# Kernel tuning notes

Hardware: AMD Instinct MI355X
Metric: run time of the kernel (lower is better)

The kernel has to match this reference:

```python
"""Hybrid decoder trunk: DEPTH pre-RMSNorm residual layers, each = (parallel gated token-mixer block) + (conv-gated MLP), followed by a final RMSNorm.

Token-mixer block (Griffin-style parallel merge): h = RMSNorm(x); one combined input projection h @ w_in whose columns are partitioned into
  [gated-DeltaNet q|k|v (short-conv'd), decay logits, beta logits, output gate | Conformer GLU input | memory cross-attn queries | 3 branch gates].
  branch A: gated DeltaNet (causal short conv on q/k/v, L2-normed q/k, per-head decay, chunked delta rule, per-head gated RMSNorm) -> D_MODEL
  branch B: Conformer conv module (GLU -> causal depthwise conv w=31 -> LayerNorm -> swish -> pointwise) -> D_MODEL
  branch C: 4-head cross-attention into mem (B, 256, D_MODEL) -> D_MODEL
  merged = sum_i sigmoid(gate_i) * y_i (per channel), x += merged @ w_o.
Channel mixer: x += W_down(silu(causal_dwconv3(W_g h)) * W_v h), h = RMSNorm(x).

Inputs: x (BATCH, SEQ, D_MODEL), mem (BATCH, 256, D_MODEL), per-layer parameters stacked on a leading DEPTH axis.
Output: (BATCH, SEQ, D_MODEL).
"""
import math
import jax, jax.numpy as jnp
from jax import lax

D_MODEL = 1024
BATCH = 4
SEQ = 4096
DEPTH = 2

MEM_LEN = 256
EPS = 1e-6
GDN_HEADS = 4
GDN_DK = 128
GDN_DV = 128
GDN_CONV = 4
GDN_CHUNK = 64
QK_A = GDN_HEADS * GDN_DK
V_A = GDN_HEADS * GDN_DV
QKV_A = 2 * QK_A + V_A
CONV_CH = 512
CONV_K = 31
XA_HEADS = 4
XA_DH = 128
XA_W = XA_HEADS * XA_DH
N_BRANCH = 3
FFN_DIM = 2816
FFN_CONV = 3
IN_DIM = QKV_A + GDN_HEADS + GDN_HEADS + V_A + 2 * CONV_CH + XA_W + N_BRANCH * D_MODEL


def _split_points():
    p0 = QKV_A
    p1 = p0 + GDN_HEADS
    p2 = p1 + GDN_HEADS
    p3 = p2 + V_A
    p4 = p3 + 2 * CONV_CH
    p5 = p4 + XA_W
    return [p0, p1, p2, p3, p4, p5]


def rmsnorm(x, w):
    xf = x.astype(jnp.float32)
    y = xf * lax.rsqrt(jnp.mean(xf * xf, axis=-1, keepdims=True) + EPS)
    return (y * w.astype(jnp.float32)).astype(x.dtype)


def layernorm(x, w, b):
    xf = x.astype(jnp.float32)
    mu = jnp.mean(xf, axis=-1, keepdims=True)
    var = jnp.mean(jnp.square(xf - mu), axis=-1, keepdims=True)
    y = (xf - mu) * lax.rsqrt(var + EPS)
    return (y * w.astype(jnp.float32) + b.astype(jnp.float32)).astype(x.dtype)


def causal_dwconv(x, w):
    K, C = w.shape
    return lax.conv_general_dilated(
        x, w[:, None, :].astype(x.dtype), window_strides=(1,), padding=[(K - 1, 0)],
        dimension_numbers=('NWC', 'WIO', 'NWC'), feature_group_count=C)


def l2norm(x):
    xf = x.astype(jnp.float32)
    return xf * lax.rsqrt(jnp.sum(xf * xf, axis=-1, keepdims=True) + EPS)


def gated_delta_rule(q, k, v, g, beta):
    """Chunked gated delta rule. q,k: (B,S,H,dk) L2-normed; v: (B,S,H,dv);
    g: (B,S,H) per-step log decay (<= 0); beta: (B,S,H) in (0,1). Returns (B,S,H,dv) float32.
    S_t = exp(g_t) S_{t-1} (I - beta_t k_t k_t^T) + beta_t k_t v_t^T ; o_t = S_t^T q_t / sqrt(dk)."""
    Bn, Sn, H, dk = q.shape
    dv = v.shape[-1]
    C = GDN_CHUNK
    N = Sn // C
    f32 = jnp.float32

    def chunk(t):
        t = t.astype(f32).reshape((Bn, N, C, H) + t.shape[3:])
        return jnp.swapaxes(t, 2, 3)

    q = chunk(q) * (dk ** -0.5)
    k = chunk(k)
    v = chunk(v)
    beta = chunk(beta)
    g = jnp.cumsum(chunk(g), axis=-1)
    idx = jnp.arange(C)
    causal = idx[:, None] >= idx[None, :]
    strict = idx[:, None] > idx[None, :]
    decay = jnp.exp(jnp.where(causal, g[..., :, None] - g[..., None, :], -jnp.inf))
    kb = k * beta[..., None]
    A = jnp.where(strict, jnp.einsum('bnhid,bnhjd->bnhij', kb, k) * decay, 0.0)
    eye = jnp.eye(C, dtype=f32)
    T = lax.linalg.triangular_solve(eye + A, jnp.broadcast_to(eye, A.shape), left_side=True, lower=True)
    u = jnp.einsum('bnhij,bnhje->bnhie', T, v * beta[..., None])
    w = jnp.einsum('bnhij,bnhjd->bnhid', T, kb * jnp.exp(g)[..., None])
    qk = jnp.where(causal, jnp.einsum('bnhid,bnhjd->bnhij', q, k) * decay, 0.0)
    q_dec = q * jnp.exp(g)[..., None]
    g_last = g[..., -1]
    k_dec = k * jnp.exp(g_last[..., None] - g)[..., None]

    def step(state, inp):
        qd_c, kd_c, u_c, w_c, qk_c, gl_c = inp
        v_new = u_c - jnp.einsum('bhcd,bhde->bhce', w_c, state)
        o = jnp.einsum('bhcd,bhde->bhce', qd_c, state) + jnp.einsum('bhij,bhje->bhie', qk_c, v_new)
        state = state * jnp.exp(gl_c)[..., None, None] + jnp.einsum('bhcd,bhce->bhde', kd_c, v_new)
        return state, o

    xs = tuple(jnp.moveaxis(t, 1, 0) for t in (q_dec, k_dec, u, w, qk, g_last))
    s0 = jnp.zeros((Bn, H, dk, dv), f32)
    _, o = lax.scan(step, s0, xs)
    return jnp.transpose(o, (1, 0, 3, 2, 4)).reshape(Bn, Sn, H, dv)


def setup_inputs(seed: int = 0) -> dict:
    key = jax.random.key(seed)
    ks = jax.random.split(key, 32)
    f32 = jnp.float32
    L = DEPTH

    def nrm(k, shape, fan_in):
        return jax.random.normal(k, shape, f32) * (fan_in ** -0.5)

    def gain(k, shape):
        return 1.0 + 0.02 * jax.random.normal(k, shape, f32)

    def bias(k, shape):
        return 0.02 * jax.random.normal(k, shape, f32)

    dt = jnp.exp(jax.random.uniform(ks[5], (L, GDN_HEADS), f32, math.log(1e-3), math.log(1e-1)))
    return {
        'x': jax.random.normal(ks[0], (BATCH, SEQ, D_MODEL), f32),
        'mem': jax.random.normal(ks[1], (BATCH, MEM_LEN, D_MODEL), f32),
        'norm_mix': gain(ks[2], (L, D_MODEL)),
        'w_in': nrm(ks[3], (L, D_MODEL, IN_DIM), D_MODEL),
        'gdn_conv_w': nrm(ks[4], (L, GDN_CONV, QKV_A), GDN_CONV),
        'gdn_dt_bias': dt + jnp.log(-jnp.expm1(-dt)),
        'gdn_a_log': jnp.log(jax.random.uniform(ks[6], (L, GDN_HEADS), f32, 1.0, 16.0)),
        'gdn_norm': gain(ks[7], (L, GDN_DV)),
        'w_gdn_out': nrm(ks[8], (L, V_A, D_MODEL), V_A),
        'cc_glu_b': bias(ks[9], (L, 2 * CONV_CH)),
        'cc_dw_w': nrm(ks[10], (L, CONV_K, CONV_CH), CONV_K),
        'cc_dw_b': bias(ks[11], (L, CONV_CH)),
        'cc_ln_w': gain(ks[12], (L, CONV_CH)),
        'cc_ln_b': bias(ks[13], (L, CONV_CH)),
        'w_cc_out': nrm(ks[14], (L, CONV_CH, D_MODEL), CONV_CH),
        'mem_norm': gain(ks[15], (L, D_MODEL)),
        'w_mem_kv': nrm(ks[16], (L, D_MODEL, 2 * XA_W), D_MODEL),
        'w_xa_out': nrm(ks[17], (L, XA_W, D_MODEL), XA_W),
        'gate_b': bias(ks[18], (L, N_BRANCH * D_MODEL)),
        'w_o': nrm(ks[19], (L, D_MODEL, D_MODEL), D_MODEL),
        'norm_ffn': gain(ks[20], (L, D_MODEL)),
        'w_up': nrm(ks[21], (L, D_MODEL, 2 * FFN_DIM), D_MODEL),
        'ffn_dw_w': nrm(ks[22], (L, FFN_CONV, FFN_DIM), FFN_CONV),
        'ffn_dw_b': bias(ks[23], (L, FFN_DIM)),
        'w_down': nrm(ks[24], (L, FFN_DIM, D_MODEL), FFN_DIM),
        'norm_final': gain(ks[25], (D_MODEL,)),
    }


def reference(x, mem, norm_mix, w_in, gdn_conv_w, gdn_dt_bias, gdn_a_log, gdn_norm, w_gdn_out,
              cc_glu_b, cc_dw_w, cc_dw_b, cc_ln_w, cc_ln_b, w_cc_out,
              mem_norm, w_mem_kv, w_xa_out, gate_b, w_o,
              norm_ffn, w_up, ffn_dw_w, ffn_dw_b, w_down, norm_final):
    Bn, Sn, D = x.shape
    Mn = mem.shape[1]
    dt = x.dtype
    f32 = jnp.float32
    for l in range(DEPTH):
        h = rmsnorm(x, norm_mix[l])
        proj = h @ w_in[l]
        qkv_a, a_a, b_a, z_a, glu_in, q_c, gate_logits = jnp.split(proj, _split_points(), axis=-1)

        qkv_a = jax.nn.silu(causal_dwconv(qkv_a, gdn_conv_w[l]))
        q_a, k_a, v_a = jnp.split(qkv_a, [QK_A, 2 * QK_A], axis=-1)
        q_a = l2norm(q_a.reshape(Bn, Sn, GDN_HEADS, GDN_DK))
        k_a = l2norm(k_a.reshape(Bn, Sn, GDN_HEADS, GDN_DK))
        v_a = v_a.reshape(Bn, Sn, GDN_HEADS, GDN_DV)
        g_a = -jnp.exp(gdn_a_log[l].astype(f32)) * jax.nn.softplus(a_a.astype(f32) + gdn_dt_bias[l].astype(f32))
        beta_a = jax.nn.sigmoid(b_a.astype(f32))
        o_a = gated_delta_rule(q_a, k_a, v_a, g_a, beta_a).astype(dt)
        o_a = rmsnorm(o_a, gdn_norm[l]) * jax.nn.silu(z_a.reshape(Bn, Sn, GDN_HEADS, GDN_DV))
        y_a = o_a.reshape(Bn, Sn, V_A) @ w_gdn_out[l]

        glu = glu_in + cc_glu_b[l]
        u = glu[..., :CONV_CH] * jax.nn.sigmoid(glu[..., CONV_CH:])
        u = causal_dwconv(u, cc_dw_w[l]) + cc_dw_b[l]
        u = jax.nn.silu(layernorm(u, cc_ln_w[l], cc_ln_b[l]))
        y_b = u @ w_cc_out[l]

        kv_m = rmsnorm(mem, mem_norm[l]) @ w_mem_kv[l]
        k_m = kv_m[..., :XA_W].reshape(Bn, Mn, XA_HEADS, XA_DH)
        v_m = kv_m[..., XA_W:].reshape(Bn, Mn, XA_HEADS, XA_DH)
        q_m = q_c.reshape(Bn, Sn, XA_HEADS, XA_DH)
        s = jnp.einsum('bshd,bmhd->bhsm', q_m, k_m).astype(f32) * (XA_DH ** -0.5)
        p = jax.nn.softmax(s, axis=-1).astype(dt)
        o_c = jnp.einsum('bhsm,bmhd->bshd', p, v_m).reshape(Bn, Sn, XA_W)
        y_c = o_c @ w_xa_out[l]

        gates = jax.nn.sigmoid((gate_logits + gate_b[l]).astype(f32)).astype(dt).reshape(Bn, Sn, N_BRANCH, D)
        merged = gates[..., 0, :] * y_a + gates[..., 1, :] * y_b + gates[..., 2, :] * y_c
        x = x + merged @ w_o[l]

        h = rmsnorm(x, norm_ffn[l])
        up = h @ w_up[l]
        g_f = causal_dwconv(up[..., :FFN_DIM], ffn_dw_w[l]) + ffn_dw_b[l]
        x = x + (jax.nn.silu(g_f) * up[..., FFN_DIM:]) @ w_down[l]
    return rmsnorm(x, norm_final)
```

## Files before the change

kernel.hip:

```cpp
#include <hip/hip_runtime.h>
#include <cstdio>
#include <cstdint>

typedef unsigned short bf16;
#define DI __device__ __forceinline__

constexpr int D = 1024, BATCH = 4, SEQ = 4096, M = BATCH * SEQ, DEPTH = 2, MEM = 256;
constexpr int IN_DIM = 6664, FF = 2816;
constexpr float EPS = 1e-6f;

DI float bf2f(bf16 v) { return __uint_as_float(((unsigned)v) << 16); }
DI bf16 f2bf(float f) { unsigned u = __float_as_uint(f); u += 0x7fffu + ((u >> 16) & 1u); return (bf16)(u >> 16); }
DI float sigm(float x) { return 1.f / (1.f + expf(-x)); }
DI float silu(float x) { return x * sigm(x); }
DI float wave_sum(float v) {
#pragma unroll
    for (int o = 1; o < 64; o <<= 1) v += __shfl_xor(v, o);
    return v;
}

__global__ void __launch_bounds__(256) k_rowprep(const float* __restrict__ x, bf16* __restrict__ xb, float* __restrict__ rowss, int rows) {
    const int row = blockIdx.x * 4 + (threadIdx.x >> 6), lane = threadIdx.x & 63;
    if (row >= rows) return;
    const float4* xr = (const float4*)(x + (size_t)row * D);
// ... 1093 lines not shown
            S0 = S0 * egl; S1 = S1 * egl; S2 = S2 * egl; S3 = S3 * egl;
            bf16x8 vb[4];
            vb[0] = pack8(v0, 0); vb[1] = pack8(v0, 1); vb[2] = pack8(v1, 0); vb[3] = pack8(v1, 1);
#pragma unroll
            for (int kk = 0; kk < 4; ++kk) {
                if (kk < 3) LD_B(fc[(kk + 1) & 1], kk + 1);
                o0 = MFMA32(fc[kk & 1][0], vb[kk], o0); o1 = MFMA32(fc[kk & 1][1], vb[kk], o1);
                S0 = MFMA32(fc[kk & 1][2], vb[kk], S0); S1 = MFMA32(fc[kk & 1][3], vb[kk], S1); S2 = MFMA32(fc[kk & 1][4], vb[kk], S2); S3 = MFMA32(fc[kk & 1][5], vb[kk], S3); }
#undef LD_B
            __builtin_amdgcn_sched_group_barrier(0x100, 6, 0);
#pragma unroll
            for (int kk = 0; kk < 3; ++kk) { __builtin_amdgcn_sched_group_barrier(0x100, 6, 0); __builtin_amdgcn_sched_group_barrier(0x008, 6, 0); }
            __builtin_amdgcn_sched_group_barrier(0x008, 6, 0);
            BAR_L();
#pragma unroll
            for (int i = 0; i < 16; ++i) { const int c = (i & 3) + 8 * (i >> 2) + 4 * hh;
                OB[c * 128 + 32 * sl + r] = o0[i]; OB[(32 + c) * 128 + 32 * sl + r] = o1[i]; }
            BAR_L();
            }
        }
    } else if (wave < 6) {
        const int hw = wave - 4;
#define SCAN_DMA(n_) do { const unsigned char* src_ = g0 + (size_t)(n_) * GDNI_UNIT + lane * 16; LAS unsigned char* dst_ = lds + ((n_) & 1) * OPB; \
            _Pragma("unroll") for (int k_ = 0; k_ < 28; ++k_) __builtin_amdgcn_global_load_lds((const unsigned*)(src_ + (k_ * 2 + hw) * 1024), (LAS unsigned*)(dst_ + (k_ * 2 + hw) * 1024), 16, 0, 0); } while (0)
#define SCAN_POLL(n_) do { if (hw == 0 && (n_) < 64) { const unsigned* fl_ = (const unsigned*)(ws + WS_FLAG) + (bh * 64 + (n_)) * 16; unsigned sp_ = 0; \
                while ((unsigned)__builtin_amdgcn_readfirstlane(__hip_atomic_load(fl_, __ATOMIC_RELAXED, __HIP_MEMORY_SCOPE_AGENT)) < (unsigned)(l + 1)) { __builtin_amdgcn_s_sleep(2); if (++sp_ > (1u << 22)) break; } } } while (0)
#define SCAN_FENCE() do { if (hw == 0) { __builtin_amdgcn_fence(__ATOMIC_ACQUIRE, "agent"); asm volatile("s_waitcnt vmcnt(0)" ::: "memory"); } } while (0)
        SCAN_POLL(0); SCAN_POLL(1); SCAN_POLL(2); SCAN_POLL(3); SCAN_POLL(4); SCAN_POLL(5); SCAN_FENCE();
        BAR_ALL();
        SCAN_DMA(0);
        BAR_ALL();
#pragma unroll 1
        for (int n = 0; n < 64; ++n) {
            if (n + 1 < 64) SCAN_DMA(n + 1);
            if ((n & 3) == 0) { SCAN_POLL(n + 6); SCAN_POLL(n + 7); SCAN_POLL(n + 8); SCAN_POLL(n + 9); SCAN_FENCE(); }
            __builtin_amdgcn_s_barrier();
            BAR_ALL();
        }
#undef SCAN_DMA
#undef SCAN_POLL
#undef SCAN_FENCE
    } else {
        const int t3 = tid - 384, c = t3 >> 1, e0 = (t3 & 1) * 64;
        const bf16* zbase = (const bf16*)(ws + WS_PZ) + ((size_t)b * SEQ + c) * 512 + h * 128 + e0; bf16* obase = (bf16*)(ws + WS_OA) + ((size_t)b * SEQ + c) * 512 + h * 128 + e0;
        f32x4 gwr[16];
#pragma unroll
        for (int j = 0; j < 16; ++j) gwr[j] = *(const f32x4*)(a.in[7] + l * 128 + e0 + 4 * j);
        u32x4 za[8], zb[8];
#define SCAN_ZLD(dst, n_) do { _Pragma("unroll") for (int j_ = 0; j_ < 8; ++j_) dst[j_] = *(const u32x4*)(zbase + (size_t)(n_) * 64 * 512 + 8 * j_); } while (0)
#define SCAN_OUT(zr, n_) do { const LAS float* orow = OB + c * 128 + e0; float ss_ = 0.f; \
            _Pragma("unroll") for (int j_ = 0; j_ < 16; ++j_) { const f32x4 ov_ = *(const LAS f32x4*)(orow + 4 * j_); ss_ += (ov_[0] * ov_[0] + ov_[1] * ov_[1]) + (ov_[2] * ov_[2] + ov_[3] * ov_[3]); } \
            ss_ += shx<1>(ss_, lane); const float rr_ = rsqrtf(ss_ * (1.f / 128.f) + EPS); bf16* op_ = obase + (size_t)(n_) * 64 * 512; \
            _Pragma("unroll") for (int j_ = 0; j_ < 8; ++j_) { const u32x4 zz = zr[j_]; const f32x4 g0_ = gwr[2 * j_], g1_ = gwr[2 * j_ + 1]; \
                const f32x4 oa_ = *(const LAS f32x4*)(orow + 8 * j_), ob_ = *(const LAS f32x4*)(orow + 8 * j_ + 4); \
                float z_[8] = {__uint_as_float(zz.x << 16), __uint_as_float(zz.x & 0xffff0000u), __uint_as_float(zz.y << 16), __uint_as_float(zz.y & 0xffff0000u), __uint_as_float(zz.z << 16), __uint_as_float(zz.z & 0xffff0000u), __uint_as_float(zz.w << 16), __uint_as_float(zz.w & 0xffff0000u)}; \
                float y_[8]; _Pragma("unroll") for (int q_ = 0; q_ < 8; ++q_) y_[q_] = (q_ < 4 ? oa_[q_] * g0_[q_] : ob_[q_ - 4] * g1_[q_ - 4]) * rr_ * (z_[q_] * fsigm(z_[q_])); \
                u32x4 w_; w_.x = cvt_pk_bf16(y_[0], y_[1]); w_.y = cvt_pk_bf16(y_[2], y_[3]); w_.z = cvt_pk_bf16(y_[4], y_[5]); w_.w = cvt_pk_bf16(y_[6], y_[7]); *(u32x4*)(op_ + 8 * j_) = w_; } } while (0)
        BAR_L();
        SCAN_ZLD(za, 0);
        BAR_L();
#pragma unroll 1
        for (int n = 0; n < 64; n += 2) {
            if (n >= 2) SCAN_OUT(zb, n - 1);
            SCAN_ZLD(zb, n + 1);
            BAR_L(); BAR_L();
            SCAN_OUT(za, n);
            if (n + 2 < 64) SCAN_ZLD(za, n + 2);
            BAR_L(); BAR_L();
        }
        SCAN_OUT(zb, 63);
#undef SCAN_OUT
#undef SCAN_ZLD
    }
}

DI void xattn_unit(const MkArgs& a, LAS unsigned char* lds, int u, int tid) {
    const int lane = tid & 63, wave = __builtin_amdgcn_readfirstlane(tid >> 6), r = lane & 31, hh = lane >> 5;
    const int qb = u & 15, bhd = u >> 4, head = bhd & 3, b = bhd >> 2;
    unsigned char* ws = a.ws;
    __syncthreads();
    { const unsigned char* ksrc = ws + WS_KVM + (size_t)bhd * 65536 + lane * 16; const unsigned char* vsrc = ksrc + MiB;
#pragma unroll
      for (int k = 0; k < 8; ++k) { __builtin_amdgcn_global_load_lds((const unsigned*)(ksrc + (k * 8 + wave) * 1024), (LAS unsigned*)(lds + (k * 8 + wave) * 1024), 16, 0, 0);
                                    __builtin_amdgcn_global_load_lds((const unsigned*)(vsrc + (k * 8 + wave) * 1024), (LAS unsigned*)(lds + 65536 + (k * 8 + wave) * 1024), 16, 0, 0); } }
    const size_t row = (size_t)b * SEQ + qb * 256 + wave * 32 + r;
    bf16* qrow = (bf16*)(ws + WS_QC) + row * 512 + head * 128;
    bf16x8 qf[8];
#pragma unroll
    for (int ks = 0; ks < 8; ++ks) qf[ks] = *(const bf16x8*)(qrow + 16 * ks + 8 * hh);
    BAR_ALL();
    float mx = -3.0e38f;
#pragma unroll 1
    for (int hf = 0; hf < 2; ++hf) {
        f32x16 sc[4];
#pragma unroll
        for (int kt = 0; kt < 4; ++kt) {
#pragma unroll
            for (int i = 0; i < 16; ++i) sc[kt][i] = 0.f;
#pragma unroll
            for (int ks = 0; ks < 8; ++ks) { const bf16x8 kf = *(const LAS bf16x8*)(lds + (32 * (4 * hf + kt) + r) * 256 + (((2 * ks + hh) ^ (r & 15)) << 4)); sc[kt] = MFMA32(kf, qf[ks], sc[kt]); } }
#pragma unroll
        for (int kt = 0; kt < 4; ++kt)
#pragma unroll
            for (int i = 0; i < 16; ++i) mx = fmaxf(mx, sc[kt][i]);
    }
    mx = fmaxf(mx, shx<32>(mx, lane));
    const float c2 = 0.08838834764831845f * 1.4426950408889634f; float sum = 0.f;
    f32x16 o[4];
#pragma unroll
    for (int t = 0; t < 4; ++t)
#pragma unroll
        for (int i = 0; i < 16; ++i) o[t][i] = 0.f;
#pragma unroll 1
    for (int hf = 0; hf < 2; ++hf) {
        f32x16 sc[4];
#pragma unroll
        for (int kt = 0; kt < 4; ++kt) {
#pragma unroll
            for (int i = 0; i < 16; ++i) sc[kt][i] = 0.f;
#pragma unroll
            for (int ks = 0; ks < 8; ++ks) { const bf16x8 kf = *(const LAS bf16x8*)(lds + (32 * (4 * hf + kt) + r) * 256 + (((2 * ks + hh) ^ (r & 15)) << 4)); sc[kt] = MFMA32(kf, qf[ks], sc[kt]); } }
#pragma unroll
        for (int kt = 0; kt < 4; ++kt) {
#pragma unroll
            for (int i = 0; i < 16; ++i) { const float pv = __builtin_amdgcn_exp2f((sc[kt][i] - mx) * c2); sc[kt][i] = pv; sum += pv; }
#pragma unroll
            for (int ks2 = 0; ks2 < 2; ++ks2) { const bf16x8 pb = pack8(sc[kt], ks2); const int ch = 2 * (2 * (4 * hf + kt) + ks2) + hh;
#pragma unroll
                for (int t = 0; t < 4; ++t) { const bf16x8 vf = *(const LAS bf16x8*)(lds + 65536 + (32 * t + r) * 512 + (((ch & ~15) | ((ch ^ r) & 15)) << 4)); o[t] = MFMA32(vf, pb, o[t]); } } }
    }
    sum += shx<32>(sum, lane);
    const float inv = __builtin_amdgcn_rcpf(sum);
#pragma unroll
    for (int t = 0; t < 4; ++t)
#pragma unroll
        for (int g = 0; g < 4; ++g) { u32x2 w; w.x = cvt_pk_bf16(o[t][4 * g] * inv, o[t][4 * g + 1] * inv); w.y = cvt_pk_bf16(o[t][4 * g + 2] * inv, o[t][4 * g + 3] * inv);
            *(u32x2*)(qrow + 32 * t + 8 * g + 4 * hh) = w; }
}
template <int N, int MASK> DI void bfly_step(float (&v)[32], int lane) {
#pragma unroll
    for (int k = 0; k < N; ++k) { const bool up = (lane & MASK) != 0; const float send = up ? v[k] : v[k + N]; const float recv = shx<MASK>(send, lane); v[k] = (up ? v[k + N] : v[k]) + recv; }
}
DI void wave_reduce32(float (&v)[32], int lane) { bfly_step<16, 32>(v, lane); bfly_step<8, 16>(v, lane); bfly_step<4, 8>(v, lane); bfly_step<2, 4>(v, lane); bfly_step<1, 2>(v, lane); v[0] += shx<1>(v[0], lane); }
DI int tok32(int lane) { return ((lane >> 5) & 1) * 16 + ((lane >> 4) & 1) * 8 + ((lane >> 3) & 1) * 4 + ((lane >> 2) & 1) * 2 + ((lane >> 1) & 1); }
DI void convmod_unit(const MkArgs& a, LAS unsigned char* lds, int u, int tid_in) {
    const int tid = opq_v(tid_in), l = a.layer, lane = tid & 63, wave = tid >> 6, c = tid;
    const int t0 = u * 64, s0 = t0 & (SEQ - 1);
    unsigned char* ws = a.ws;
    LAS bf16* xs = (LAS bf16*)lds;
    __syncthreads();
    { const bf16* src = (const bf16*)(ws + WS_UPRE);
      for (int i = tid; i < 94 * 64; i += NTHR) { const int rr = i >> 6, ch = (i & 63) * 8; u32x4 v = {0u, 0u, 0u, 0u};
          if (s0 + rr - 30 >= 0) v = *(const u32x4*)(src + (size_t)(t0 + rr - 30) * 512 + ch);
          *(LAS u32x4*)(xs + rr * 512 + ch) = v; } }
    const float* cw = a.in[10] + l * 31 * 512 + c; const float cb = a.in[11][l * 512 + c];
    const float lw = a.in[12][l * 512 + c], lb = a.in[13][l * 512 + c];
    __syncthreads();
#pragma unroll 1
    for (int hf = 0; hf < 2; ++hf) {
        float y[32];
#pragma unroll
        for (int i = 0; i < 32; ++i) y[i] = cb;
        LAS bf16* xc = opq_l16(xs + c + hf * 32 * 512); LAS float* part = opq_l((LAS float*)(lds + 98304) + wave * 32); LAS float* pall = opq_l((LAS float*)(lds + 98304));
#pragma unroll 1
        for (int j0 = 0; j0 < 32; j0 += 8) {
            float wt[8];
#pragma unroll
            for (int q = 0; q < 8; ++q) wt[q] = (j0 + q < 31) ? cw[(j0 + q) * 512] : 0.f;
            LAS bf16* xj = opq_l16(xc + j0 * 512);
#pragma unroll
            for (int q = 0; q < 8; ++q) { if (j0 + q < 31) {
#pragma unroll
                for (int i = 0; i < 32; ++i) y[i] += wt[q] * bf2f(xj[(q + i) * 512]); } }
        }
        { float t[32];
#pragma unroll
          for (int i = 0; i < 32; ++i) t[i] = y[i];
          wave_reduce32(t, lane); if ((lane & 1) == 0) part[tok32(lane)] = t[0]; }
        __syncthreads();
        if (tid < 32) { float mu = 0.f;
#pragma unroll
            for (int w = 0; w < 8; ++w) mu += pall[w * 32 + tid];
            pall[512 + tid] = mu * (1.f / 512.f); }
        __syncthreads();
#pragma unroll
        for (int i = 0; i < 32; i += 4) { const f32x4 m4 = *(const LAS f32x4*)(pall + 512 + i); y[i] -= m4[0]; y[i + 1] -= m4[1]; y[i + 2] -= m4[2]; y[i + 3] -= m4[3]; }
        { float t[32];
#pragma unroll
          for (int i = 0; i < 32; ++i) t[i] = y[i] * y[i];
          wave_reduce32(t, lane); if ((lane & 1) == 0) part[256 + tok32(lane)] = t[0]; }
        __syncthreads();
        if (tid < 32) { float var = 0.f;
#pragma unroll
            for (int w = 0; w < 8; ++w) var += pall[256 + w * 32 + tid];
            pall[544 + tid] = rsqrtf(var * (1.f / 512.f) + EPS); }
        __syncthreads();
        unsigned uo = (unsigned)((t0 + hf * 32) * 512 + c) * 2u; unsigned char* ubase = ws + WS_UB;
#pragma unroll
        for (int i = 0; i < 32; i += 4) { const f32x4 r4 = *(const LAS f32x4*)(pall + 544 + i);
#pragma unroll
            for (int j = 0; j < 4; ++j) { const float v = y[i + j] * r4[j] * lw + lb; *(bf16*)(ubase + uo) = f2bf(v * fsigm(v)); uo += 1024u; }
            asm volatile("" : "+v"(uo) :: "memory"); }
    }
}

constexpr size_t WS_QN = 174 * MiB, WS_KN = 190 * MiB, WS_VV = 206 * MiB;
DI void phase2_gdn(const MkArgs& a, LAS unsigned char* lds) {
    const int tid = hw_tid(), bx = opq_s(blockIdx.x), G = gridDim.x;
    if (bx < 16) gdn_scan_mfma(a, lds, bx, tid);
    else { const int gx = bx & 7, j = (bx - 16) >> 3, nj = (G - 16 - gx + 7) >> 3;
        for (int q = j; q < 128; q += nj) gdn_prep_unit(a, lds, (gx + 8 * (q & 1)) * 64 + (q >> 1), tid);
        __syncthreads();
        if (tid == 0) __hip_atomic_fetch_add((unsigned*)(a.ws + WS_QCNT) + a.layer * 16 + 8, 1u, __ATOMIC_RELAXED, __HIP_MEMORY_SCOPE_AGENT); }
    unsigned* cnt = (unsigned*)(a.ws + WS_QCNT) + a.layer * 16; volatile LAS int* qslot = (volatile LAS int*)(lds + LDS_BYTES - 128);
    constexpr int NG1 = CV_NP1 / 8, NG0 = CV_NP0 / 8; const int lnext = a.layer + 1;
    const int nitems = 512 + NG1 + (lnext < DEPTH ? NG0 + 16 : 0);
    bool gate_open = false;
    for (;;) {
        __syncthreads();
        if (tid == 0) *qslot = (int)__hip_atomic_fetch_add(cnt, 1u, __ATOMIC_RELAXED, __HIP_MEMORY_SCOPE_AGENT);
        __syncthreads();
        const int w = *qslot;
        if (w >= nitems) break;
        const int tq = opq_v(tid);
        LAS float* scr = (LAS float*)(lds + (tq >> 6) * 16384);
        if (w < 256) xattn_unit(a, lds, w, tq);
        else if (w < 512) {
            if (!gate_open) {
                if (tq == 0) { const unsigned* pd = (const unsigned*)(a.ws + WS_QCNT) + a.layer * 16 + 8; const unsigned need = (unsigned)(G - 16); unsigned sp = 0;
                    while (__hip_atomic_load(pd, __ATOMIC_RELAXED, __HIP_MEMORY_SCOPE_AGENT) < need) { __builtin_amdgcn_s_sleep(2); if (++sp > (1u << 22)) break; } }
                __syncthreads(); gate_open = true; }
            convmod_unit(a, lds, w - 256, tq); }
        else if (w < 512 + NG1) conv_p1_item(a, a.layer, (w - 512) * NWAVES + (tq >> 6), scr, tq & 63);
        else if (w < 512 + NG1 + NG0) conv_p0_item(a, lnext, (w - 512 - NG1) * NWAVES + (tq >> 6), scr, tq & 63);
        else conv_aux_item(a, lnext, w - 512 - NG1 - NG0, tq);
    }
}
DI void phase3_convmod(const MkArgs& a, LAS unsigned char* lds) {
    const int tid = hw_tid(), bx = opq_s(blockIdx.x);
    for (int u = bx; u < 256; u += gridDim.x) convmod_unit(a, lds, u, tid);
}

#define XB_TMO      128
#define XB_XCNT(j)  (256  + 64 * (j))
#define XB_XSUB(j)  (1280 + 64 * (j))
#define XB_XGEN(j)  (2304 + 64 * (j))
#define XB_TOP      3328
#define XB_TOPGEN   3392
#define XCD_BAR_WORDS 3456
#define XB_SPIN_CAP (1u << 18)
DI unsigned xb_ld(unsigned* p)              { return __hip_atomic_load(p, __ATOMIC_RELAXED, __HIP_MEMORY_SCOPE_AGENT); }
DI unsigned xb_add(unsigned* p, unsigned v) { return __hip_atomic_fetch_add(p, v, __ATOMIC_RELAXED, __HIP_MEMORY_SCOPE_AGENT); }
DI unsigned xb_xcc_id() { return (unsigned)__builtin_amdgcn_s_getreg((3 << 11) | 20) & 0xFu; }
#define XB_SPIN(cond, bar) do { unsigned _sp = 0; while (cond) { __builtin_amdgcn_s_sleep(1); \
    if ((++_sp & 255u) == 0u) { if (xb_ld(&(bar)[XB_TMO])) break; if (_sp > XB_SPIN_CAP) { atomicAdd(&(bar)[XB_TMO], 1u); break; } } } } while (0)
struct XcdBarrier { unsigned* bar; unsigned x; volatile LAS unsigned* st; };
DI XcdBarrier xcd_barrier_post(unsigned* bar, volatile LAS unsigned* st) {
    XcdBarrier b; b.bar = bar; b.x = xb_xcc_id(); b.st = st;
    if (hw_tid() == 0) (void)xb_add(&bar[XB_XCNT(b.x)], 1u);
    return b;
}
DI void xcd_barrier_complete(unsigned* bar, unsigned x, unsigned& nloc, unsigned& nx) {
    const unsigned G = gridDim.x * gridDim.y * gridDim.z;
    unsigned sum, cnt, mine, sp = 0u;
    for (;;) {
        sum = 0u; cnt = 0u; mine = 0u;
#pragma unroll
        for (unsigned j = 0; j < 16; ++j) { const unsigned c = xb_ld(&bar[XB_XCNT(j)]); sum += c; cnt += (c > 0u) ? 1u : 0u; mine = (j == x) ? c : mine; }
        if (sum == G) break;
        __builtin_amdgcn_s_sleep(1);
        if ((++sp & 255u) == 0u) { if (xb_ld(&bar[XB_TMO])) break; if (sp > XB_SPIN_CAP) { atomicAdd(&bar[XB_TMO], 1u); break; } }
    }
    nloc = mine > 0u ? mine : 1u; nx = cnt > 0u ? cnt : 1u;
}
DI void xcd_barrier(const XcdBarrier& b) {
    asm volatile("s_waitcnt vmcnt(0)" ::: "memory");
    __syncthreads();
    if (hw_tid() == 0) {
        unsigned* bar = b.bar; asm volatile("" : "+s"(bar));
        __builtin_amdgcn_s_waitcnt(0);
        unsigned nloc = b.st[0], nx = b.st[1];
        if (nloc == 0u) { xcd_barrier_complete(bar, b.x, nloc, nx); b.st[0] = nloc; b.st[1] = nx; }
        const unsigned old = xb_add(&bar[XB_XSUB(b.x)], 1u);
        const unsigned gen = old / nloc;
        if (old + 1u == (gen + 1u) * nloc) {
            __builtin_amdgcn_fence(__ATOMIC_RELEASE, "agent");
            asm volatile("s_waitcnt vmcnt(0)" ::: "memory");
            const unsigned og = xb_add(&bar[XB_TOP], 1u);
            const unsigned tg = og / nx;
            if (og + 1u == (tg + 1u) * nx) xb_add(&bar[XB_TOPGEN], 1u);
            else XB_SPIN(xb_ld(&bar[XB_TOPGEN]) == tg, bar);
            __builtin_amdgcn_fence(__ATOMIC_ACQUIRE, "agent");
            xb_add(&bar[XB_XGEN(b.x)], 1u);
            asm volatile("s_waitcnt vmcnt(0)" ::: "memory");
        } else {
            XB_SPIN(xb_ld(&bar[XB_XGEN(b.x)]) == gen, bar);
            __builtin_amdgcn_fence(__ATOMIC_ACQUIRE, "agent");
            asm volatile("s_waitcnt vmcnt(0)" ::: "memory");
        }
    }
    __syncthreads();
}

__global__ void __launch_bounds__(NTHR, 2) mk_fwd(MkArgs a) {
    extern __shared__ __attribute__((aligned(16))) unsigned char lds_raw[];
    LAS unsigned char* lds = (LAS unsigned char*)lds_raw;
    cg::grid_group grid = cg::this_grid();
    volatile LAS unsigned* bst = (volatile LAS unsigned*)(lds + LDS_BYTES - 64);
    if (threadIdx.x < 16) bst[threadIdx.x] = 0u;
    if ((threadIdx.x & 63) == 0) ((volatile LAS unsigned char*)lds)[LDS_BYTES - 256 + (int)__builtin_amdgcn_s_getreg((5 << 11) | 4)] = (unsigned char)(threadIdx.x >> 6);
    __syncthreads();
    const XcdBarrier xbar = xcd_barrier_post((unsigned*)(a.ws + 4096), bst);
    const int lo = a.ph_lo, hi = a.ph_hi;
#define IN(k) (lo <= (k) && (k) < hi)
#define SEAM(k) do { if (IN(k) && IN((k) + 1)) { if ((k) == 0) grid.sync(); else xcd_barrier(xbar); } } while (0)
#if defined(__HIP_DEVICE_COMPILE__)
#define KARG_(T, off) (*(T const __attribute__((address_space(4)))*)(kp_ + (off)))
#define PHASE_WS const __attribute__((address_space(4))) char* kp_ = (const __attribute__((address_space(4))) char*)__builtin_amdgcn_kernarg_segment_ptr(); asm volatile("" : "+s"(kp_)); \
    MkArgs b; _Pragma("unroll") for (int k_ = 0; k_ < 26; ++k_) b.in[k_] = (const float*)KARG_(__attribute__((address_space(1))) float*, 8 * k_); \
    b.out = (float*)KARG_(__attribute__((address_space(1))) float*, 208); unsigned char* ws = (unsigned char*)KARG_(__attribute__((address_space(1))) unsigned char*, 216); b.ws = ws; b.layer = l; b.ph_lo = 0; b.ph_hi = 0; b.pad = 0
#else
#define PHASE_WS unsigned char* ws = a.ws; MkArgs b = a; b.layer = l
#endif
#pragma unroll
    for (int l = 0; l < DEPTH; ++l) {
        const int g0 = 8 * l;
        if (l == 0) { if (IN(g0 + 0)) { PHASE_WS; phase_convert0(b, lds); }
            SEAM(g0 + 0); }
        if (IN(g0 + 1)) { PHASE_WS;
            phase_ablogits(b);
            SchedProj S{(const char*)(ws + WS_XB), (const char*)(ws + WS_WIN), (const char*)(ws + WS_MEMN), (const char*)(ws + WS_WKV), (int)gridDim.x, opq_s(blockIdx.x)};
            EpiProj E{(const float*)(ws + WS_ROWSSA), (bf16*)(ws + WS_PQ), (bf16*)(ws + WS_KVM), b.in[9] + l * 1024};
            pg8::gemm_stream(lds, S, E);
            zero_f32((float*)(ws + WS_ROWSSB), M);
        }
        SEAM(g0 + 1);
        if (IN(g0 + 2)) { PHASE_WS; phase2_gdn(b, lds); }
        SEAM(g0 + 2);
        if (IN(g0 + 4)) { PHASE_WS;
            EpiD1 E{(const float*)(ws + WS_ROWSSA), b.in[18] + l * 3072, ws + WS_GS + (size_t)opq_s(blockIdx.x) * 131072, (bf16*)(ws + WS_MERGED)};
            SchedD1 S{(const char*)ws, (int)gridDim.x, opq_s(blockIdx.x)}; pg8::gemm_stream(lds, S, E);
        }
        SEAM(g0 + 4);
        if (IN(g0 + 5)) { PHASE_WS;
            SchedRes S{(const char*)(ws + WS_MERGED), (const char*)(ws + WS_WO), D, (int)gridDim.x, opq_s(blockIdx.x)};
            EpiRes E{l == 0 ? b.in[0] : (const float*)b.out, b.out, (bf16*)(ws + WS_XB), (float*)(ws + WS_ROWSSB)};
            pg8::gemm_stream(lds, S, E);
            zero_f32((float*)(ws + WS_ROWSSA), M);
        }
        SEAM(g0 + 5);
        if (IN(g0 + 6)) { PHASE_WS;
            SchedFFN S{(const char*)(ws + WS_XB), (const char*)(ws + WS_WUP), (int)gridDim.x, opq_s(blockIdx.x)};
            EpiFFN E{(const float*)(ws + WS_ROWSSB), b.in[22] + l * 3 * FF, b.in[23] + l * FF, (bf16*)(ws + WS_ACT)};
            pg8::gemm_stream(lds, S, E);
        }
        SEAM(g0 + 6);
        if (IN(g0 + 7)) { PHASE_WS;
            SchedRes S{(const char*)(ws + WS_ACT), (const char*)(ws + WS_WDOWN), FF, (int)gridDim.x, opq_s(blockIdx.x)};
            EpiRes E{(const float*)b.out, b.out, (bf16*)(ws + WS_XB), (float*)(ws + WS_ROWSSA)};
            pg8::gemm_stream(lds, S, E);
        }
        SEAM(g0 + 7);
    }
    if (IN(8 * DEPTH)) { const int l = 0; PHASE_WS; phase_final(b); }
#undef IN
#undef SEAM
}

static int mk_grid() {
    static int grid = 0;
    if (grid == 0) {
        int dev = 0, cus = 0, per_cu = 0;
        hipGetDevice(&dev); hipDeviceGetAttribute(&cus, hipDeviceAttributeMultiprocessorCount, dev);
        hipFuncSetAttribute((const void*)mk_fwd, hipFuncAttributeMaxDynamicSharedMemorySize, LDS_BYTES);
        hipOccupancyMaxActiveBlocksPerMultiprocessor(&per_cu, (const void*)mk_fwd, NTHR, LDS_BYTES);
        if (per_cu < 1) { fprintf(stderr, "mk_fwd: occupancy query says %d blocks/CU\n", per_cu); per_cu = 1; }
        grid = cus;
        (void)hipGetLastError();
    }
    return grid;
}
static void mk_launch(const MkArgs& base, int layer, int lo, int hi, hipStream_t stream) {
    MkArgs a = base; a.layer = layer; a.ph_lo = lo; a.ph_hi = hi; a.pad = 0;
    void* args[] = {(void*)&a};
    hipError_t e = hipLaunchCooperativeKernel((const void*)mk_fwd, dim3(mk_grid()), dim3(NTHR), args, LDS_BYTES, stream);
    if (e != hipSuccess) fprintf(stderr, "cooperative launch failed: %s\n", hipGetErrorString(e));
}

extern "C" void kernel_launch(void* const* d_in, const int* in_sizes, int n_in, void* d_out, int out_size, void* d_ws, size_t ws_size, hipStream_t stream) {
    if (ws_size < WS_NEED) { fprintf(stderr, "kernel_launch: workspace too small (%zu)\n", ws_size); return; }
    const float* x_in = (const float*)d_in[0];
    const float* norm_mix = (const float*)d_in[2]; const float* w_in = (const float*)d_in[3]; const float* gdn_conv_w = (const float*)d_in[4];
    const float* gdn_norm = (const float*)d_in[7];
    const float* w_gdn_out = (const float*)d_in[8]; const float* cc_dw_w = (const float*)d_in[10];
    const float* cc_dw_b = (const float*)d_in[11]; const float* cc_ln_w = (const float*)d_in[12]; const float* cc_ln_b = (const float*)d_in[13];
    const float* w_cc_out = (const float*)d_in[14];
    const float* w_xa_out = (const float*)d_in[17]; const float* gate_b = (const float*)d_in[18]; const float* w_o = (const float*)d_in[19];
    const float* norm_ffn = (const float*)d_in[20]; const float* w_up = (const float*)d_in[21]; const float* ffn_dw_w = (const float*)d_in[22];
    const float* ffn_dw_b = (const float*)d_in[23]; const float* w_down = (const float*)d_in[24]; const float* norm_final = (const float*)d_in[25];
    float* xo = (float*)d_out; char* ws = (char*)d_ws;
    float* rowss = (float*)(ws + WS_ROWSSA); float* gdec = (float*)(ws + WS_GDEC); float* beta = (float*)(ws + WS_BETA);
    bf16* kvm = (bf16*)(ws + WS_KVM); bf16* xb = (bf16*)(ws + WS_XB);
    bf16 *Pq = (bf16*)(ws + WS_PQ), *Pk = (bf16*)(ws + WS_PK), *Pv = (bf16*)(ws + WS_PV), *Pz = (bf16*)(ws + WS_PZ), *upre = (bf16*)(ws + WS_UPRE), *qc = (bf16*)(ws + WS_QC);
    bf16 *qn = (bf16*)(ws + WS_QN), *kn = (bf16*)(ws + WS_KN), *vv = (bf16*)(ws + WS_VV), *oa = (bf16*)(ws + WS_OA), *ub = (bf16*)(ws + WS_UB);
    MkArgs base{};
    for (int i = 0; i < 26; ++i) base.in[i] = (const float*)d_in[i];
    base.out = xo; base.ws = (unsigned char*)d_ws;

    hipMemsetAsync((char*)d_ws, 0, 262144, stream);
    mk_launch(base, 0, 0, 8 * DEPTH + 1, stream);
}
```

Baseline: 1.982 ms.

## Fuse final RMSNorm into last layer's down-projection GEMM epilogue

```diff
diff --git a/kernel.hip b/kernel.hip
--- a/kernel.hip
+++ b/kernel.hip
@@ -1419,6 +1419,46 @@
     __syncthreads();
 }
 
+struct EpiResFinal {
+    const float* xin; float* out; float* rowss; const float* wfin; XcdBarrier xb;
+    DI void operator()(f32x4 (&acc)[2][2][4][2], const GUnit& u, int wr, int wc, int fr, int fq, int lane, int wid) const {
+        const int row0 = u.pm * 256 + wr * 64 + fr, col0 = u.pn * 256 + wc * 32 + 8 * fq;
+#pragma unroll
+        for (int am = 0; am < 4; ++am) { const int ai = am >> 1, mh = (am & 1) * 2;
+            f32x4 xi[2][2][2];
+#pragma unroll
+            for (int m = 0; m < 2; ++m)
+#pragma unroll
+                for (int bj = 0; bj < 2; ++bj) { const size_t off = (size_t)(row0 + ai * 128 + (mh + m) * 16) * D + col0 + bj * 128;
+                    xi[m][bj][0] = *(const f32x4*)(xin + off); xi[m][bj][1] = *(const f32x4*)(xin + off + 4); }
+            asm volatile("" ::: "memory");
+#pragma unroll
+            for (int m = 0; m < 2; ++m) { const int row = row0 + ai * 128 + (mh + m) * 16; float ss = 0.f;
+#pragma unroll
+                for (int bj = 0; bj < 2; ++bj) { const f32x4 x0 = xi[m][bj][0] + acc[ai][bj][mh + m][0], x1 = xi[m][bj][1] + acc[ai][bj][mh + m][1];
+                    acc[ai][bj][mh + m][0] = x0; acc[ai][bj][mh + m][1] = x1;
+                    ss += (x0[0] * x0[0] + x0[1] * x0[1]) + (x0[2] * x0[2] + x0[3] * x0[3]) + (x1[0] * x1[0] + x1[1] * x1[1]) + (x1[2] * x1[2] + x1[3] * x1[3]); }
+                ss += shx<16>(ss, lane); ss += shx<32>(ss, lane);
+                if (fq == 0) atomicAdd(rowss + row, ss); }
+            asm volatile("" ::: "memory"); }
+        xcd_barrier(xb);
+        f32x4 wv[2][2];
+#pragma unroll
+        for (int bj = 0; bj < 2; ++bj) { wv[bj][0] = *(const f32x4*)(wfin + col0 + bj * 128); wv[bj][1] = *(const f32x4*)(wfin + col0 + bj * 128 + 4); }
+        float rr8[2][4];
+#pragma unroll
+        for (int ai = 0; ai < 2; ++ai)
+#pragma unroll
+            for (int m = 0; m < 4; ++m) rr8[ai][m] = __hip_atomic_load(rowss + row0 + ai * 128 + m * 16, __ATOMIC_RELAXED, __HIP_MEMORY_SCOPE_AGENT);
+#pragma unroll
+        for (int ai = 0; ai < 2; ++ai)
+#pragma unroll
+            for (int m = 0; m < 4; ++m) { const float r = rsqrtf(rr8[ai][m] * (1.f / D) + EPS); const size_t ro = (size_t)(row0 + ai * 128 + m * 16) * D + col0;
+#pragma unroll
+                for (int bj = 0; bj < 2; ++bj) { *(f32x4*)(out + ro + bj * 128) = acc[ai][bj][m][0] * r * wv[bj][0]; *(f32x4*)(out + ro + bj * 128 + 4) = acc[ai][bj][m][1] * r * wv[bj][1]; } }
+    }
+};
+
 __global__ void __launch_bounds__(NTHR, 2) mk_fwd(MkArgs a) {
     extern __shared__ __attribute__((aligned(16))) unsigned char lds_raw[];
     LAS unsigned char* lds = (LAS unsigned char*)lds_raw;
@@ -1474,12 +1514,16 @@
         SEAM(g0 + 6);
         if (IN(g0 + 7)) { PHASE_WS;
             SchedRes S{(const char*)(ws + WS_ACT), (const char*)(ws + WS_WDOWN), FF, (int)gridDim.x, opq_s(blockIdx.x)};
-            EpiRes E{(const float*)b.out, b.out, (bf16*)(ws + WS_XB), (float*)(ws + WS_ROWSSA)};
-            pg8::gemm_stream(lds, S, E);
-        }
-        SEAM(g0 + 7);
-    }
-    if (IN(8 * DEPTH)) { const int l = 0; PHASE_WS; phase_final(b); }
+            if (l == DEPTH - 1 && IN(8 * DEPTH) && gridDim.x == 256) {
+                EpiResFinal E{(const float*)b.out, b.out, (float*)(ws + WS_ROWSSA), b.in[25], xbar};
+                pg8::gemm_stream(lds, S, E);
+            } else {
+                EpiRes E{(const float*)b.out, b.out, (bf16*)(ws + WS_XB), (float*)(ws + WS_ROWSSA)};
+                pg8::gemm_stream(lds, S, E); }
+        }
+        if (!(l == DEPTH - 1 && gridDim.x == 256)) SEAM(g0 + 7);
+    }
+    if (IN(8 * DEPTH) && gridDim.x != 256) { const int l = 0; PHASE_WS; phase_final(b); }
 #undef IN
 #undef SEAM
 }
```

Result: no change. 1.972 ms (-0.5%).
